# Optimization experiments

Measured on AMD Instinct MI355X. Metric: run time of the kernel, lower is better.

The kernel has to match this reference:

```python
import math
import jax, jax.numpy as jnp
from jax import lax
import numpy as np

D_MODEL = 1024
BATCH = 16
SEQ = 256
DEPTH = 4
DEC_BATCH = 2
DEC_SEQ = 1024
PAST_LEN = 512

GRID_W = 64
D_MIX = D_MODEL
H_A = 4
DA = 64
H_B = 4
DB = 64
NA_ROWS = 8
NA_COLS = 16
NA_QCB = 16
NA_KCB = NA_QCB + NA_COLS
H_C = 4
DC = 64
CHUNK = 64
D_FF = 4 * D_MODEL
QBLK = 128
ROPE_BASE = 10000.0
EPS = 1e-5
ALPHA = (2 * DEPTH) ** 0.25
BETA = (8 * DEPTH) ** -0.25
A_QK = H_A * 2 * DA
A_V = H_A * 2 * DA
B_W = H_B * DB
C_W = H_C * DC
C_GATES = 4 * H_C
IN_SIZES = (A_QK, A_QK, A_V, B_W, B_W, B_W, C_W, C_W, C_W, C_W, C_GATES)
N_IN = A_QK * 2 + A_V + 3 * B_W + 4 * C_W + C_GATES


def layer_norm(x, g, b):
    xf = x.astype(jnp.float32)
    mu = jnp.mean(xf, -1, keepdims=True)
    var = jnp.mean(jnp.square(xf - mu), -1, keepdims=True)
    return ((xf - mu) * lax.rsqrt(var + EPS) * g.astype(jnp.float32) + b.astype(jnp.float32)).astype(x.dtype)


def head_rms(x, g):
    xf = x.astype(jnp.float32)
    return xf * lax.rsqrt(jnp.mean(xf * xf, -1, keepdims=True) + EPS) * g.astype(jnp.float32)


def merge_heads(x):
    b, h, n, d = x.shape
    return x.transpose(0, 2, 1, 3).reshape(b, n, h * d)


def split_proj(p, gate_bias):
    b, n, _ = p.shape
    offs = np.cumsum(IN_SIZES)[:-1].tolist()
    aq, ak, av, bq, bk, bv, cq, ck, cv, co, cg = jnp.split(p, offs, axis=-1)
    two = lambda t: t.reshape(b, n, H_A, 2, DA).transpose(0, 2, 1, 3, 4)
    heads = lambda t, h: t.reshape(b, n, h, -1).transpose(0, 2, 1, 3)
    gates = (cg + gate_bias).astype(jnp.float32).reshape(b, n, 4, H_C).transpose(0, 2, 3, 1)
    return (two(aq), two(ak), heads(av, H_A), heads(bq, H_B), heads(bk, H_B), heads(bv, H_B),
            heads(cq, H_C), heads(ck, H_C), heads(cv, H_C), heads(co, H_C), gates)


def map_query_blocks(fn, q):
    b, h, nq = q.shape[:3]
    nb = nq // QBLK
    qb = jnp.moveaxis(q.reshape(b, h, nb, QBLK, *q.shape[3:]), 2, 0)
    out = lax.map(fn, qb)
    return jnp.moveaxis(out, 0, 2).reshape(b, h, nq, -1)


def rope_1d(x, cos, sin):
    half = x.shape[-1] // 2
    x1, x2 = x[..., :half], x[..., half:]
    return jnp.concatenate([x1 * cos - x2 * sin, x1 * sin + x2 * cos], axis=-1)


def axial_rope(x):
    n = x.shape[2]
    dh = DA // 2
    nf = dh // 2
    freqs = ROPE_BASE ** (-jnp.arange(nf, dtype=jnp.float32) / nf)
    t = jnp.arange(n)
    row = (t // GRID_W).astype(jnp.float32)
    col = (t % GRID_W).astype(jnp.float32)
    ar = (row[:, None] * freqs).reshape(n, 1, nf)
    ac = (col[:, None] * freqs).reshape(n, 1, nf)
    xf = x.astype(jnp.float32)
    out = jnp.concatenate([rope_1d(xf[..., :dh], jnp.cos(ar), jnp.sin(ar)),
                           rope_1d(xf[..., dh:], jnp.cos(ac), jnp.sin(ac))], axis=-1)
    return out.astype(x.dtype)


def diff_lambda_value(lp, lam_init):
    lp = lp.astype(jnp.float32)
    return jnp.exp(jnp.sum(lp[0] * lp[1])) - jnp.exp(jnp.sum(lp[2] * lp[3])) + lam_init


def diff_attention(q, k, v, lam, g, lam_init):
    scale = DA ** -0.5

    def block(qb):
        s = jnp.einsum('bhqmd,bhkmd->bhmqk', qb, k).astype(jnp.float32) * scale
        p = jax.nn.softmax(s, axis=-1)
        a = p[:, :, 0] - lam * p[:, :, 1]
        return jnp.einsum('bhqk,bhkv->bhqv', a.astype(v.dtype), v)

    o = map_query_blocks(block, q)
    return (head_rms(o, g) * (1.0 - lam_init)).astype(v.dtype)


def dense_attention(q, k, v):
    scale = q.shape[-1] ** -0.5

    def block(qb):
        s = jnp.einsum('bhqd,bhkd->bhqk', qb, k).astype(jnp.float32) * scale
        p = jax.nn.softmax(s, axis=-1)
        return jnp.einsum('bhqk,bhkd->bhqd', p.astype(v.dtype), v)

    return map_query_blocks(block, q)


def neighbourhood_attention(q, k, v, ctx_k, ctx_v, rpb):
    b, h, n, d = q.shape
    rows = n // GRID_W
    kh = min(NA_ROWS, rows)
    ncb = GRID_W // NA_QCB
    r = jnp.arange(rows)
    key_rows = jnp.clip(r - kh // 2, 0, rows - kh)[:, None] + jnp.arange(kh)[None, :]
    qcol = jnp.arange(GRID_W).reshape(ncb, NA_QCB)
    win_start = jnp.clip(qcol - NA_COLS // 2, 0, GRID_W - NA_COLS)
    blk_start = jnp.clip(jnp.arange(ncb) * NA_QCB - NA_COLS // 2, 0, GRID_W - NA_KCB)
    key_cols = blk_start[:, None] + jnp.arange(NA_KCB)[None, :]
    kc = key_cols[:, None, :]
    valid = (kc >= win_start[..., None]) & (kc < win_start[..., None] + NA_COLS)
    dr = key_rows - r[:, None] + NA_ROWS - 1
    dc = kc - qcol[..., None] + NA_COLS - 1
    bias = jnp.take(jnp.take(rpb, dr, axis=1, mode='clip'), dc, axis=3, mode='clip').astype(jnp.float32)
    bias = jnp.where(valid, bias, -jnp.inf).transpose(0, 1, 3, 4, 2, 5)
    qg = q.reshape(b, h, rows, ncb, NA_QCB, d)
    gather = lambda t: jnp.take(jnp.take(t.reshape(b, h, rows, GRID_W, d), key_rows, axis=2), key_cols, axis=4)
    kg = gather(k)
    vg = gather(v)
    scale = d ** -0.5
    s_loc = jnp.einsum('bhrjcd,bhrijkd->bhrjcik', qg, kg).astype(jnp.float32) * scale + bias[None]
    nloc = kh * NA_KCB
    s_loc = s_loc.reshape(b, h, rows, ncb, NA_QCB, nloc)
    s_ctx = jnp.einsum('bhrjcd,bhld->bhrjcl', qg, ctx_k).astype(jnp.float32) * scale
    p = jax.nn.softmax(jnp.concatenate([s_loc, s_ctx], axis=-1), axis=-1).astype(v.dtype)
    p_loc = p[..., :nloc].reshape(b, h, rows, ncb, NA_QCB, kh, NA_KCB)
    o = (jnp.einsum('bhrjcik,bhrijkd->bhrjcd', p_loc, vg)
         + jnp.einsum('bhrjcl,bhld->bhrjcd', p[..., nloc:], ctx_v))
    return o.reshape(b, h, n, d)


def mlstm_chunked(q, k, v, ig, lf, c0, n0, m0):
    b, h, n, _ = q.shape
    nc = n // CHUNK
    chunks = lambda t: jnp.moveaxis(t.reshape(b, h, nc, CHUNK, *t.shape[3:]), 2, 0)
    tri = jnp.tril(jnp.ones((CHUNK, CHUNK), bool))

    def step(carry, xs):
        cm, nm, m = carry
        qc, kc, vc, ic, fc = xs
        bcum = jnp.cumsum(fc, axis=-1)
        dmat = jnp.where(tri, bcum[..., :, None] - bcum[..., None, :] + ic[..., None, :], -jnp.inf)
        inter = bcum + m[..., None]
        m_t = jnp.maximum(inter, jnp.max(dmat, -1))
        s = jnp.einsum('bhtd,bhsd->bhts', qc, kc) * jnp.exp(dmat - m_t[..., None])
        e = jnp.exp(inter - m_t)
        num = e[..., None] * jnp.einsum('bhtd,bhdv->bhtv', qc, cm) + jnp.einsum('bhts,bhsv->bhtv', s, vc)
        den = e * jnp.einsum('bhtd,bhd->bht', qc, nm) + jnp.sum(s, -1)
        hout = num / jnp.maximum(jnp.abs(den), jnp.exp(-m_t))[..., None]
        b_tot = bcum[..., -1]
        g = b_tot[..., None] - bcum + ic
        m_new = jnp.maximum(b_tot + m, jnp.max(g, -1))
        decay = jnp.exp(b_tot + m - m_new)
        wk = jnp.exp(g - m_new[..., None])
        c_new = decay[..., None, None] * cm + jnp.einsum('bhs,bhsd,bhsv->bhdv', wk, kc, vc)
        n_new = decay[..., None] * nm + jnp.einsum('bhs,bhsd->bhd', wk, kc)
        return (c_new, n_new, m_new), hout

    (cf, nf, mf), hs = lax.scan(step, (c0, n0, m0), tuple(chunks(t) for t in (q, k, v, ig, lf)))
    return jnp.moveaxis(hs, 0, 2).reshape(b, h, n, -1), cf, nf, mf


def mlstm_mix(q, k, v, o, gates, g, c0, n0, m0):
    f32 = jnp.float32
    qf = q.astype(f32) * DC ** -0.5
    kf, vf = k.astype(f32), v.astype(f32)
    c0, n0, m0 = c0.astype(f32), n0.astype(f32), m0.astype(f32)
    i_fw, f_fw, i_bw, f_bw = gates[:, 0], gates[:, 1], gates[:, 2], gates[:, 3]
    h_f, cf, nf, mf = mlstm_chunked(qf, kf, vf, i_fw, jax.nn.log_sigmoid(f_fw), c0[:, 0], n0[:, 0], m0[:, 0])
    flip = lambda t: jnp.flip(t, axis=2)
    h_b, cb, nb, mb = mlstm_chunked(flip(qf), flip(kf), flip(vf), flip(i_bw), flip(jax.nn.log_sigmoid(f_bw)),
                                    c0[:, 1], n0[:, 1], m0[:, 1])
    hsum = h_f + flip(h_b)
    out = head_rms(hsum, g[:, None, :]) * jax.nn.sigmoid(o.astype(f32))
    return (out.astype(q.dtype), jnp.stack([cf, cb], 1), jnp.stack([nf, nb], 1), jnp.stack([mf, mb], 1))


def adaln(cond, w, b):
    return jnp.split(jax.nn.silu(cond) @ w + b, 6, axis=-1)


def channel_mix(x, shift, scale, gate, w1, w2, g, b):
    hmod = x * (1 + scale) + shift
    y = jnp.square(jax.nn.relu(hmod @ w1)) @ w2
    return layer_norm(ALPHA * x + gate * y, g, b)


def context_mix(h, wi, gb, lam, lam_init, dg, mg):
    b, l, _ = h.shape
    aq, ak, av, bq, bk, bv, cq, ck, cv, co, gates = split_proj(h @ wi, gb)
    oa = diff_attention(aq, ak, av, lam, dg, lam_init)
    ob = dense_attention(bq, bk, bv)
    zc = jnp.zeros((b, 2, H_C, DC, DC), jnp.float32)
    zn = jnp.zeros((b, 2, H_C, DC), jnp.float32)
    zm = jnp.zeros((b, 2, H_C), jnp.float32)
    oc, sc, sn, sm = mlstm_mix(cq, ck, cv, co, gates, mg, zc, zn, zm)
    mix = jnp.concatenate([merge_heads(oa), merge_heads(ob), merge_heads(oc)], -1).astype(h.dtype)
    return mix, ak.reshape(b, H_A, l, 2 * DA), av, bk, bv, sc, sn, sm


def latent_mix(h, wi, gb, lam, lam_init, dg, mg, rpb, ca_k, ca_v, cb_k, cb_v, s_c, s_n, s_m):
    b = h.shape[0]
    aq, ak, av, bq, bk, bv, cq, ck, cv, co, gates = split_proj(h @ wi, gb)
    lc = ca_k.shape[2]
    ka = jnp.concatenate([ca_k.reshape(b, H_A, lc, 2, DA).astype(ak.dtype), axial_rope(ak)], axis=2)
    va = jnp.concatenate([ca_v.astype(av.dtype), av], axis=2)
    oa = diff_attention(axial_rope(aq), ka, va, lam, dg, lam_init)
    ob = neighbourhood_attention(bq, bk, bv, cb_k.astype(bk.dtype), cb_v.astype(bv.dtype), rpb)
    oc, _, _, _ = mlstm_mix(cq, ck, cv, co, gates, mg, s_c, s_n, s_m)
    return jnp.concatenate([merge_heads(oa), merge_heads(ob), merge_heads(oc)], -1).astype(h.dtype)


def setup_inputs(seed: int = 0) -> dict:
# ... rest of the reference not shown
```

## Files before the change

kernel.hip:

```cpp
#include <hip/hip_runtime.h>
#include <hip/hip_cooperative_groups.h>
#include <cstdio>
namespace cg = cooperative_groups;

#ifndef IM
#define IM 0xffff
#endif
#ifndef IM
#define IM 0xffff
#endif
#ifndef DUPM
#define DUPM 0
#endif
#ifndef PHM
#define PHM 0xffff
#endif
#ifndef SINGLE_LAUNCH
#define SINGLE_LAUNCH 1
#endif

#define LAS __attribute__((address_space(3)))
typedef unsigned short bf16_t;
typedef __attribute__((ext_vector_type(8))) short bf16x8;
typedef __attribute__((ext_vector_type(4))) short bf16x4;
// ... 18 lines not shown
constexpr size_t OFF_PT_BV = OFF_PT_AV + al256((size_t)NTOK * 512 * 2);
constexpr size_t OFF_PT_CV = OFF_PT_BV + al256((size_t)NTOK * 256 * 2);
constexpr size_t OFF_PT_CK = OFF_PT_CV + al256((size_t)NTOK * 256 * 2);
constexpr size_t OFF_G = OFF_PT_CK + al256((size_t)NTOK * 256 * 2);
constexpr size_t OFF_MIX = OFF_G + al256((size_t)NTOK * 16 * 4);
constexpr size_t OFF_Y = OFF_MIX + al256((size_t)NTOK * DM * 2);
constexpr size_t OFF_U = OFF_Y + al256((size_t)NTOK * DM * 4);
constexpr size_t OFF_CAK = OFF_U + al256((size_t)NTOK * DFF * 2);
constexpr size_t OFF_CAVT = OFF_CAK + al256((size_t)32 * 512 * 128 * 2);
constexpr size_t OFF_CBK = OFF_CAVT + al256((size_t)32 * 512 * 128 * 2);
constexpr size_t OFF_CBVT = OFF_CBK + al256((size_t)32 * 512 * 64 * 2);
constexpr size_t OFF_C0T = OFF_CBVT + al256((size_t)32 * 512 * 64 * 2);
constexpr size_t OFF_ROPE = OFF_C0T + al256((size_t)64 * 64 * 64 * 2);
constexpr size_t OFF_LAM = OFF_ROPE + al256((size_t)2 * 1024 * 4);
constexpr size_t OFF_BAR = OFF_LAM + 256;
constexpr size_t OFF_LNCNT = OFF_BAR + 13824;
constexpr size_t OFF_MIXCTR = OFF_BAR + 15360;
constexpr size_t OFF_STATS = OFF_BAR + 16384;
constexpr size_t WS_END = OFF_STATS + (size_t)NTOK * 16 * 8;

constexpr size_t O_YP = 0, O_YS = 4194304, O_AK = 6291456, O_AV = 14680064, O_BK = 23068672, O_BV = 27262976,
                 O_NC = 31457280, O_NN = 33554432, O_NM = 33587200;

struct Params {
    const float* x_prompt; const float* x_sample; const float* cache_a_k; const float* cache_a_v;
    const float* cache_b_k; const float* cache_b_v; const float* state_c; const float* state_n;
    const float* state_m; const float* c; const float* c_ctx; const float* w_in; const float* gate_bias;
    const float* diff_lambda; const float* diff_norm_g; const float* nat_rpb; const float* mlstm_norm_g;
    const float* w_out; const float* ada_w; const float* ada_b; const float* ln1_g; const float* ln1_b;
    const float* ln2_g; const float* ln2_b; const float* w_mlp1; const float* w_mlp2;
    float* out; unsigned char* ws; int ph_lo; int ph_hi;
};

DI int opaque_v(int x) { asm volatile("" : "+v"(x)); return x; }
DI int opaque_s(int x) { x = __builtin_amdgcn_readfirstlane(x); asm volatile("" : "+s"(x)); return x; }
DI size_t opaque_zero() { size_t z = 0; asm volatile("" : "+s"(z)); return z; }
DI unsigned char* opaque_ws(unsigned char* w) { return w + opaque_zero(); }
DI float* opaque_out(float* w) { return w + opaque_zero(); }
DI unsigned short f2bf(float x) { unsigned u = __float_as_uint(x); u += 0x7fffu + ((u >> 16) & 1u); return (unsigned short)(u >> 16); }
DI float bf2f(unsigned short h) { return __uint_as_float(((unsigned)h) << 16); }
DI unsigned pack2(float a, float b) { return (unsigned)f2bf(a) | ((unsigned)f2bf(b) << 16); }
DI f32x4 mfma16(bf16x8 a, bf16x8 b, f32x4 c) { return __builtin_amdgcn_mfma_f32_16x16x32_bf16(a, b, c, 0, 0, 0); }
DI float fexp2(float x) { return __builtin_amdgcn_exp2f(x); }
DI bf16x8 pack8(float a0, float a1, float a2, float a3, float a4, float a5, float a6, float a7) {
    uint4 u;
    asm volatile("v_cvt_pk_bf16_f32 %0, %4, %5\n\tv_cvt_pk_bf16_f32 %1, %6, %7\n\tv_cvt_pk_bf16_f32 %2, %8, %9\n\tv_cvt_pk_bf16_f32 %3, %10, %11\n\ts_nop 1"
                 : "=&v"(u.x), "=&v"(u.y), "=&v"(u.z), "=&v"(u.w)
                 : "v"(a0), "v"(a1), "v"(a2), "v"(a3), "v"(a4), "v"(a5), "v"(a6), "v"(a7));
    return __builtin_bit_cast(bf16x8, u);
}
DI bf16x8 cat4(bf16x4 a, bf16x4 b) { return __builtin_shufflevector(a, b, 0, 1, 2, 3, 4, 5, 6, 7); }
DI float wave_sum(float v) {
#pragma unroll
    for (int o = 32; o > 0; o >>= 1) v += __shfl_xor(v, o);
    return v;
}
DI float grp_sum(float v) { v += __shfl_xor(v, 16); v += __shfl_xor(v, 32); return v; }
DI float grp_max(float v) { v = fmaxf(v, __shfl_xor(v, 16)); v = fmaxf(v, __shfl_xor(v, 32)); return v; }

DI void transpose_job(const float* __restrict__ src, bf16_t* __restrict__ dst, int R, int C, int Cpad, int nmat, float* tile, bool blocked = false) {
    const int tid = threadIdx.x;
    const int rt = R >> 6, ct = Cpad >> 6, per = rt * ct, total = per * nmat;
    for (int it = blockIdx.x; it < total; it += gridDim.x) {
        const int mat = it / per, rem = it - mat * per;
        const int r0 = (rem / ct) << 6, c0 = (rem % ct) << 6;
        const float* s = src + (size_t)mat * R * C;
        bf16_t* d = dst + (size_t)mat * Cpad * R;
#pragma unroll
        for (int i = 0; i < 4; ++i) {
            const int r = (tid >> 4) + 16 * i, c = (tid & 15) * 4;
            float4 v = make_float4(0.f, 0.f, 0.f, 0.f);
            if (c0 + c < C) v = *(const float4*)(s + (size_t)(r0 + r) * C + c0 + c);
            tile[r * 65 + c + 0] = v.x; tile[r * 65 + c + 1] = v.y; tile[r * 65 + c + 2] = v.z; tile[r * 65 + c + 3] = v.w;
        }
        __syncthreads();
        {
            const int c = tid >> 2, rs = (tid & 3) * 16;
            uint4 o0, o1;
            o0.x = pack2(tile[(rs + 0) * 65 + c], tile[(rs + 1) * 65 + c]);
            o0.y = pack2(tile[(rs + 2) * 65 + c], tile[(rs + 3) * 65 + c]);
            o0.z = pack2(tile[(rs + 4) * 65 + c], tile[(rs + 5) * 65 + c]);
            o0.w = pack2(tile[(rs + 6) * 65 + c], tile[(rs + 7) * 65 + c]);
            o1.x = pack2(tile[(rs + 8) * 65 + c], tile[(rs + 9) * 65 + c]);
            o1.y = pack2(tile[(rs + 10) * 65 + c], tile[(rs + 11) * 65 + c]);
            o1.z = pack2(tile[(rs + 12) * 65 + c], tile[(rs + 13) * 65 + c]);
            o1.w = pack2(tile[(rs + 14) * 65 + c], tile[(rs + 15) * 65 + c]);
            uint4* dp = blocked ? (uint4*)(d + ((size_t)((r0 + rs) >> 5) * Cpad + (c0 + c)) * 32 + ((r0 + rs) & 31))
                                : (uint4*)(d + (size_t)(c0 + c) * R + r0 + rs);
            dp[0] = o0; dp[1] = o1;
        }
        __syncthreads();
    }
}

DI void convert_job(const float* __restrict__ src, bf16_t* __restrict__ dst, size_t n) {
    for (size_t i = ((size_t)blockIdx.x * 256 + threadIdx.x) * 8; i < n; i += (size_t)gridDim.x * 256 * 8) {
        const float4 a = *(const float4*)(src + i), b = *(const float4*)(src + i + 4);
        uint4 o; o.x = pack2(a.x, a.y); o.y = pack2(a.z, a.w); o.z = pack2(b.x, b.y); o.w = pack2(b.z, b.w);
        *(uint4*)(dst + i) = o;
    }
}

DI void prep0(const Params& pin, unsigned char* smem) {
    const Params& p = pin; unsigned char* const ws_ = opaque_ws(pin.ws); float* const out_ = opaque_out(pin.out); const int tid = opaque_v(threadIdx.x);
    {
        float* sl = (float*)smem; float* red = (float*)(smem + 12288);
        for (int i = tid; i < 3072; i += 256) {
            const int cnd = i >> 10, k = i & 1023;
            const float v = (cnd == 0) ? p.c_ctx[k] : p.c[(cnd - 1) * 1024 + k];
            sl[i] = v / (1.f + __expf(-v));
        }
        __syncthreads();
        float* mod = (float*)(ws_ + OFF_MOD);
        const int kg = tid >> 4, cl = tid & 15;
        for (int it = blockIdx.x; it < 384; it += gridDim.x) {
            const int l = it / 96, j0 = (it % 96) * 64;
            const float* w = p.ada_w + (size_t)l * 1024 * 6144 + j0 + cl * 4;
            float4 a0 = make_float4(0, 0, 0, 0), a1 = a0, a2 = a0;
#pragma unroll 8
            for (int kk = 0; kk < 64; ++kk) {
                const int k = kg * 64 + kk;
                const float4 wv = *(const float4*)(w + (size_t)k * 6144);
                const float s0 = sl[k], s1 = sl[1024 + k], s2 = sl[2048 + k];
                a0.x += s0 * wv.x; a0.y += s0 * wv.y; a0.z += s0 * wv.z; a0.w += s0 * wv.w;
                a1.x += s1 * wv.x; a1.y += s1 * wv.y; a1.z += s1 * wv.z; a1.w += s1 * wv.w;
                a2.x += s2 * wv.x; a2.y += s2 * wv.y; a2.z += s2 * wv.z; a2.w += s2 * wv.w;
            }
            __syncthreads();
            float* r = red + kg * 192 + cl * 4;
            r[0] = a0.x; r[1] = a0.y; r[2] = a0.z; r[3] = a0.w;
            r[64] = a1.x; r[65] = a1.y; r[66] = a1.z; r[67] = a1.w;
            r[128] = a2.x; r[129] = a2.y; r[130] = a2.z; r[131] = a2.w;
            __syncthreads();
            if (tid < 192) {
                const int cnd = tid >> 6, col = tid & 63;
                float s = 0.f;
#pragma unroll
                for (int q = 0; q < 16; ++q) s += red[q * 192 + tid];
                mod[(l * 3 + cnd) * 6144 + j0 + col] = s + p.ada_b[l * 6144 + j0 + col];
            }
        }
        __syncthreads();
    }
    if (blockIdx.x == gridDim.x - 1) {
        float* rope = (float*)(ws_ + OFF_ROPE);
        for (int i = tid; i < 1024; i += 256) {
            const int pos = i >> 4, j = i & 15;
            const float freq = powf(10000.f, -(float)j / 16.f);
            float s, c; sincosf((float)pos * freq, &s, &c);
            rope[i] = c; rope[1024 + i] = s;
        }
        if (tid < 4) {
            const float* lp = p.diff_lambda + tid * 256;
            float s1 = 0.f, s2 = 0.f;
            for (int i = 0; i < 64; ++i) { s1 += lp[i] * lp[64 + i]; s2 += lp[128 + i] * lp[192 + i]; }
            const float li = 0.8f - 0.6f * expf(-0.3f * (float)tid);
            float* lam = (float*)(ws_ + OFF_LAM);
            lam[tid * 2] = expf(s1) - expf(s2) + li; lam[tid * 2 + 1] = li;
        }
    }
    float* tile = (float*)smem;
    transpose_job(p.w_in, (bf16_t*)(ws_ + OFF_WT_IN), 1024, NIN, NINP, 4, tile);
    transpose_job(p.w_out, (bf16_t*)(ws_ + OFF_WT_OUT), 1024, 1024, 1024, 4, tile);
    transpose_job(p.w_mlp1, (bf16_t*)(ws_ + OFF_WT_1), 1024, 4096, 4096, 4, tile);
    transpose_job(p.w_mlp2, (bf16_t*)(ws_ + OFF_WT_2), 4096, 1024, 1024, 4, tile);
    transpose_job(p.cache_a_v, (bf16_t*)(ws_ + OFF_CAVT), 512, 128, 128, 32, tile, true);
    transpose_job(p.cache_b_v, (bf16_t*)(ws_ + OFF_CBVT), 512, 64, 64, 32, tile, true);
    transpose_job(p.state_c, (bf16_t*)(ws_ + OFF_C0T), 64, 64, 64, 64, tile);
    convert_job(p.cache_a_k, (bf16_t*)(ws_ + OFF_CAK), (size_t)32 * 512 * 128);
    convert_job(p.cache_b_k, (bf16_t*)(ws_ + OFF_CBK), (size_t)32 * 512 * 64);
}

DI void prep1(const Params& pin) {
    const Params& p = pin; unsigned char* const ws_ = opaque_ws(pin.ws); float* const out_ = opaque_out(pin.out); const int tid_ = opaque_v(threadIdx.x); const int lane = tid_ & 63, wave = tid_ >> 6;
    const float* mod = (const float*)(ws_ + OFF_MOD);
    float* X = (float*)(ws_ + OFF_X);
    bf16_t* H = (bf16_t*)(ws_ + OFF_H);
    for (int row = blockIdx.x * 4 + wave; row < NTOK; row += gridDim.x * 4) {
        const float* src = row < NCTX ? p.x_prompt + (size_t)row * 1024 : p.x_sample + (size_t)(row - NCTX) * 1024;
        const int cnd = row < NCTX ? 0 : 1 + ((row - NCTX) >> 10);
        const float* md = mod + (size_t)cnd * 6144;
#pragma unroll
        for (int j = 0; j < 4; ++j) {
            const int c = lane * 4 + 256 * j;
            const float4 v = *(const float4*)(src + c);
            *(float4*)(X + (size_t)row * 1024 + c) = v;
            const float4 sh = *(const float4*)(md + c), sc = *(const float4*)(md + 1024 + c);
            uint2 o; o.x = pack2(v.x * (1.f + sc.x) + sh.x, v.y * (1.f + sc.y) + sh.y);
            o.y = pack2(v.z * (1.f + sc.z) + sh.z, v.w * (1.f + sc.w) + sh.w);
            *(uint2*)(H + (size_t)row * 1024 + c) = o;
        }
    }
}

enum { EPI_INPROJ = 0, EPI_LN1 = 1, EPI_RELU2 = 2, EPI_LN2 = 3 };

DI void epi_inproj(const Params& p, unsigned char* ws_, float* out_, int layer, const float* T, int rowbase, int colbase, int lane) {
    if (colbase >= NIN) return;
    bf16_t* P = (bf16_t*)(ws_ + OFF_P);
    const bool latent = rowbase >= NCTX;
    const int seq_tok0 = latent ? (NCTX + ((rowbase - NCTX) & ~1023)) : (rowbase & ~255);
    const int nseq = latent ? 1024 : 256;
    const int bctx = seq_tok0 >> 8;
    const int n0 = rowbase - seq_tok0;
    if (colbase >= 3328) {
        float* G = (float*)(ws_ + OFF_G);
        const float bias = p.gate_bias[layer * 16 + (lane & 15)];
        for (int rr = 0; rr < 16; ++rr) {
            const int r = rr * 4 + (lane >> 4);
            G[(size_t)(rowbase + r) * 16 + (lane & 15)] = T[r * 65 + (lane & 15)] + bias;
        }
// ... 74 lines not shown
#pragma unroll
        for (int q = 0; q < 16; ++q) a[q] = __hip_atomic_load(sp8 + q, __ATOMIC_RELAXED, __HIP_MEMORY_SCOPE_AGENT);
#pragma unroll
        for (int q = 0; q < 16; ++q) { t1 += __uint_as_float((unsigned)a[q]); t2 += __uint_as_float((unsigned)(a[q] >> 32)); }
    }
    const float mu = t1 * (1.f / 1024.f);
    const float rstd = rsqrtf(fmaxf(t2 * (1.f / 1024.f) - mu * mu, 0.f) + LN_EPS);
    const float lng = (WHICH == 1 ? p.ln1_g : p.ln2_g)[l * 1024 + col], lnb = (WHICH == 1 ? p.ln1_b : p.ln2_b)[l * 1024 + col];
    if (last) {
        float* op = out_ + (size_t)rowbase * 1024 + col;
#pragma unroll 8
        for (int r = 0; r < 64; ++r) op[(size_t)r * 1024] = (T[r * 65 + lane] - __shfl(mu, r)) * __shfl(rstd, r) * lng + lnb;
    } else {
        const float* nmd = (WHICH == 1) ? md : mod + (size_t)((l + 1) * 3 + cnd) * 6144;
        const float sh = nmd[(WHICH == 1 ? 3072 : 0) + col], sc1p = 1.f + nmd[(WHICH == 1 ? 4096 : 1024) + col];
        float* xp = X + (size_t)rowbase * 1024 + col;
        bf16_t* hp = H + (size_t)rowbase * 1024 + col;
#pragma unroll 8
        for (int r = 0; r < 64; ++r) {
            const float o = (T[r * 65 + lane] - __shfl(mu, r)) * __shfl(rstd, r) * lng + lnb;
            xp[(size_t)r * 1024] = o;
            hp[(size_t)r * 1024] = f2bf(o * sc1p + sh);
        }
    }
}

template <int EPI>
DI void gemm_phase(const Params& pin, int layer, size_t offA, size_t offB, int ntn, int K, int ldc,
                   unsigned char* smem) {
    const Params& p = pin; unsigned char* const ws_ = opaque_ws(pin.ws); float* const out_ = opaque_out(pin.out); const int tid = opaque_v(threadIdx.x), lane = tid & 63, wave = opaque_s(tid >> 6);
    const bf16_t* __restrict__ A = (const bf16_t*)(ws_ + offA); const bf16_t* __restrict__ Bt = (const bf16_t*)(ws_ + offB);
    const int wm = wave >> 1, wn = wave & 1;
    const int lr = lane & 15, g = lane >> 4;
    const int ntm = NTOK / 128;
    const int ntiles = ntm * ntn, nk = K >> 6;
    for (int tile = blockIdx.x; tile < ntiles; tile += gridDim.x) {
        const int tm = tile % ntm, tn = tile / ntm;
        const int m0 = tm * 128, n0 = tn * 128;
        f32x4 acc[4][4];
#pragma unroll
        for (int mi = 0; mi < 4; ++mi)
#pragma unroll
            for (int ni = 0; ni < 4; ++ni) acc[mi][ni] = (f32x4){0.f, 0.f, 0.f, 0.f};
        const bf16_t* Ag = A + (size_t)m0 * K;
        const bf16_t* Bg = Bt + (size_t)n0 * K;
        const bf16_t* ag = Ag + (size_t)(wave * 32 + (lane >> 3)) * K + (((lane & 7) ^ (lane >> 3)) << 3);
        const bf16_t* bg = Bg + (size_t)(wave * 32 + (lane >> 3)) * K + (((lane & 7) ^ (lane >> 3)) << 3);
#pragma unroll
        for (int j = 0; j < 4; ++j) {
            __builtin_amdgcn_global_load_lds((const unsigned*)(ag + (size_t)j * 8 * K), (LAS unsigned*)(smem + (wave * 4 + j) * 1024), 16, 0, 0);
            __builtin_amdgcn_global_load_lds((const unsigned*)(bg + (size_t)j * 8 * K), (LAS unsigned*)(smem + 16384 + (wave * 4 + j) * 1024), 16, 0, 0);
        }
        asm volatile("s_waitcnt vmcnt(0)" ::: "memory");
        __syncthreads();
        for (int kt = 0; kt < nk; ++kt) {
            const unsigned char* cur = smem + (kt & 1) * 32768;
            unsigned char* nxt = smem + ((kt + 1) & 1) * 32768;
            if (kt + 1 < nk) {
                const int k0 = (kt + 1) << 6;
#pragma unroll
                for (int j = 0; j < 4; ++j) {
                    __builtin_amdgcn_global_load_lds((const unsigned*)(ag + (size_t)j * 8 * K + k0), (LAS unsigned*)(nxt + (wave * 4 + j) * 1024), 16, 0, 0);
                    __builtin_amdgcn_global_load_lds((const unsigned*)(bg + (size_t)j * 8 * K + k0), (LAS unsigned*)(nxt + 16384 + (wave * 4 + j) * 1024), 16, 0, 0);
                }
            }
#pragma unroll
            for (int kk = 0; kk < 2; ++kk) {
                bf16x8 af[4], bfr[4];
#pragma unroll
                for (int mi = 0; mi < 4; ++mi) {
                    const int row = wm * 64 + mi * 16 + lr;
                    af[mi] = *(const bf16x8*)(cur + row * 128 + (((kk * 4 + g) ^ (row & 7)) << 4));
                }
#pragma unroll
                for (int ni = 0; ni < 4; ++ni) {
                    const int row = wn * 64 + ni * 16 + lr;
                    bfr[ni] = *(const bf16x8*)(cur + 16384 + row * 128 + (((kk * 4 + g) ^ (row & 7)) << 4));
                }
#pragma unroll
                for (int mi = 0; mi < 4; ++mi)
#pragma unroll
                    for (int ni = 0; ni < 4; ++ni) acc[mi][ni] = mfma16(af[mi], bfr[ni], acc[mi][ni]);
            }
            asm volatile("s_waitcnt vmcnt(0)" ::: "memory");
            __syncthreads();
        }
        if (EPI == EPI_LN1 || EPI == EPI_LN2) {
            const int rb = m0 + wm * 64, cb = n0 + wn * 64;
            const int cnd = rb < NCTX ? 0 : 1 + ((rb - NCTX) >> 10);
            const float* gp = (const float*)(ws_ + OFF_MOD) + (size_t)(layer * 3 + cnd) * 6144 + (EPI == EPI_LN1 ? 2048 : 5120) + cb + lr;
            const float* xp = (const float*)(ws_ + OFF_X) + (size_t)(rb + 4 * g) * 1024 + cb + lr;
            float gt[4];
#pragma unroll
            for (int ni = 0; ni < 4; ++ni) gt[ni] = gp[ni * 16];
#pragma unroll
            for (int mh = 0; mh < 2; ++mh) {
                f32x4 xv[2][4];
#pragma unroll
                for (int m2 = 0; m2 < 2; ++m2)
#pragma unroll
                    for (int ni = 0; ni < 4; ++ni)
#pragma unroll
                        for (int i = 0; i < 4; ++i) xv[m2][ni][i] = xp[(size_t)((mh * 2 + m2) * 16 + i) * 1024 + ni * 16];
#pragma unroll
                for (int m2 = 0; m2 < 2; ++m2)
#pragma unroll
                    for (int ni = 0; ni < 4; ++ni)
#pragma unroll
                        for (int i = 0; i < 4; ++i) acc[mh * 2 + m2][ni][i] = ALPHA * xv[m2][ni][i] + gt[ni] * acc[mh * 2 + m2][ni][i];
                __builtin_amdgcn_sched_barrier(0);
            }
        }
        float* T = (float*)smem + wave * (64 * 65);
#pragma unroll
        for (int mi = 0; mi < 4; ++mi)
#pragma unroll
            for (int ni = 0; ni < 4; ++ni)
#pragma unroll
                for (int i = 0; i < 4; ++i) T[(mi * 16 + 4 * g + i) * 65 + ni * 16 + lr] = acc[mi][ni][i];
// ... 567 lines not shown
    const bf16_t* VT = (const bf16_t*)(ws_ + OFF_PT_CV) + (size_t)tok0 * 256 + (size_t)(h * 64 + lr) * 32 + 8 * g;
    f32x4 C[4];
#pragma unroll
    for (int vb = 0; vb < 4; ++vb) C[vb] = (f32x4){0.f, 0.f, 0.f, 0.f};
    float nacc = 0.f;
#pragma unroll 4
    for (int u = 0; u < 8; ++u) {
        const int s0 = u * 32;
        const bf16x8 kf = *(const bf16x8*)(KT + (size_t)u * 256 * 32);
        const float4 a0 = *(const float4*)(aA + s0 + 8 * g), a1 = *(const float4*)(aA + s0 + 8 * g + 4);
        const float av[8] = {a0.x, a0.y, a0.z, a0.w, a1.x, a1.y, a1.z, a1.w};
        float kw[8];
#pragma unroll
        for (int j = 0; j < 8; ++j) { kw[j] = bf2f((unsigned short)kf[j]) * fexp2((av[j] - Mfin) * LOG2E); nacc += kw[j]; }
        const bf16x8 af = pack8(kw[0], kw[1], kw[2], kw[3], kw[4], kw[5], kw[6], kw[7]);
#pragma unroll
        for (int vb = 0; vb < 4; ++vb) {
            const bf16x8 vf = *(const bf16x8*)(VT + (size_t)u * 256 * 32 + vb * 16 * 32);
            C[vb] = mfma16(af, vf, C[vb]);
        }
    }
    const size_t sidx = (size_t)((b * 4 + l) * 2 + dir) * 4 + h;
    float* oc = out_ + O_NC + sidx * 4096;
#pragma unroll
    for (int vb = 0; vb < 4; ++vb)
#pragma unroll
        for (int i = 0; i < 4; ++i) oc[(wave * 16 + 4 * g + i) * 64 + vb * 16 + lr] = C[vb][i];
    nacc = grp_sum(nacc);
    if (g == 0) out_[O_NN + sidx * 64 + wave * 16 + lr] = nacc;
    if (wave == 0 && lane == 0) out_[O_NM + sidx] = Ffin + Mfin;
}

DI void mixer_phase(const Params& p, int l, unsigned char* smem) {
    const int tid_ = opaque_v(threadIdx.x); const int lane = tid_ & 63, wave = tid_ >> 6;
    unsigned* ctr = (unsigned*)(p.ws + OFF_MIXCTR) + l;
    volatile unsigned* slot = (volatile unsigned*)(smem + 66560 + 16);
    for (;;) {
        __syncthreads();
        if (tid_ == 0) *slot = __hip_atomic_fetch_add(ctr, 1u, __ATOMIC_RELAXED, __HIP_MEMORY_SCOPE_AGENT);
        __syncthreads();
        const int it = (int)*slot;
        if (it >= 1408) break;
        if (it < 256) { item_diffattn_lat(p, l, it >> 7, (it >> 5) & 3, it & 31, smem, wave, lane); }
        else if (it < 384) { const int i = it - 256; item_mlstm<true>(p, l, i >> 6, (i >> 4) & 3, i & 15, smem, wave, lane); }
        else if (it < 512) { const int i = it - 384; item_mlstm_state(p, l, i >> 3, (i >> 1) & 3, i & 1, smem, wave, lane); }
        else if (it < 640) { const int i = it - 512; item_na(p, l, i >> 6, (i >> 4) & 3, i & 15, smem, wave, lane); }
        else if (it < 896) { const int i = it - 640; item_diffattn<false>(p, l, i >> 4, (i >> 2) & 3, i & 3, smem, wave, lane); }
        else if (it < 1152) { const int i = it - 896; item_mlstm<false>(p, l, i >> 4, (i >> 2) & 3, i & 3, smem, wave, lane); }
        else { const int i = it - 1152; item_dense(p, i >> 4, (i >> 2) & 3, i & 3, smem, wave, lane); }
    }
}

#define XB_TMO      128
#define XB_XCNT(j)  (256  + 64 * (j))
#define XB_XSUB(j)  (1280 + 64 * (j))
#define XB_XGEN(j)  (2304 + 64 * (j))
#define XB_TOP      3328
#define XB_TOPGEN   3392
#define XCD_BAR_WORDS 3456
#define XB_SPIN_CAP (1u << 18)

__device__ __forceinline__ unsigned xb_ld(unsigned* p)              { return __hip_atomic_load(p, __ATOMIC_RELAXED, __HIP_MEMORY_SCOPE_AGENT); }
__device__ __forceinline__ unsigned xb_add(unsigned* p, unsigned v) { return __hip_atomic_fetch_add(p, v, __ATOMIC_RELAXED, __HIP_MEMORY_SCOPE_AGENT); }
__device__ __forceinline__ unsigned xb_xcc_id() { return (unsigned)__builtin_amdgcn_s_getreg((3 << 11) | 20) & 0xFu; }
#define XB_SPIN(cond, bar) do { unsigned _sp = 0; while (cond) { __builtin_amdgcn_s_sleep(1); \
    if ((++_sp & 255u) == 0u) { if (xb_ld(&(bar)[XB_TMO])) break; if (_sp > XB_SPIN_CAP) { atomicAdd(&(bar)[XB_TMO], 1u); break; } } } } while (0)

struct XcdBarrier {
    unsigned* bar; unsigned x;
    volatile LAS unsigned* st;
};

__device__ __forceinline__ XcdBarrier xcd_barrier_post(unsigned* bar, volatile LAS unsigned* st) {
    XcdBarrier b; b.bar = bar; b.x = xb_xcc_id(); b.st = st;
    if (threadIdx.x == 0) (void)xb_add(&bar[XB_XCNT(b.x)], 1u);
    return b;
}
__device__ __forceinline__ void xcd_barrier_complete(unsigned* bar, unsigned x, unsigned& nloc, unsigned& nx) {
    const unsigned G = gridDim.x * gridDim.y * gridDim.z;
    unsigned sum, cnt, mine, sp = 0u;
    for (;;) {
        sum = 0u; cnt = 0u; mine = 0u;
// ... 8 lines not shown

__device__ __forceinline__ void xcd_barrier(const XcdBarrier& b) {
    asm volatile("s_waitcnt vmcnt(0)" ::: "memory");
    __syncthreads();
    if (threadIdx.x == 0) {
        unsigned* bar = b.bar;
        __builtin_amdgcn_s_waitcnt(0);
        unsigned nloc = b.st[0], nx = b.st[1];
        if (nloc == 0u) { xcd_barrier_complete(bar, b.x, nloc, nx); b.st[0] = nloc; b.st[1] = nx; }
        const unsigned old = xb_add(&bar[XB_XSUB(b.x)], 1u);
        const unsigned gen = old / nloc;
        if (old + 1u == (gen + 1u) * nloc) {
            __builtin_amdgcn_fence(__ATOMIC_RELEASE, "agent");
            asm volatile("s_waitcnt vmcnt(0)" ::: "memory");
            const unsigned og = xb_add(&bar[XB_TOP], 1u);
            const unsigned tg = og / nx;
            if (og + 1u == (tg + 1u) * nx) xb_add(&bar[XB_TOPGEN], 1u);
            else XB_SPIN(xb_ld(&bar[XB_TOPGEN]) == tg, bar);
            __builtin_amdgcn_fence(__ATOMIC_ACQUIRE, "agent");
            xb_add(&bar[XB_XGEN(b.x)], 1u);
            asm volatile("s_waitcnt vmcnt(0)" ::: "memory");
        } else {
            XB_SPIN(xb_ld(&bar[XB_XGEN(b.x)]) == gen, bar);
            __builtin_amdgcn_fence(__ATOMIC_ACQUIRE, "agent");
            asm volatile("s_waitcnt vmcnt(0)" ::: "memory");
        }
    }
    __syncthreads();
}


constexpr int N_PHASES = 2 + 5 * 4;

__global__ void __launch_bounds__(256, 2) fwd_kernel(Params p) {
    __shared__ __attribute__((aligned(16))) unsigned char smem[66560 + 32];
    if (threadIdx.x == 0) *(uint4*)(smem + 66560) = make_uint4(0u, 0u, 0u, 0u);
    __syncthreads();
    XcdBarrier xb = xcd_barrier_post((unsigned*)(p.ws + OFF_BAR), (volatile LAS unsigned*)(smem + 66560));
    for (int ph = p.ph_lo; ph < p.ph_hi; ++ph) {
        if (ph > p.ph_lo) {
            if (p.ph_hi > 1000) cg::this_grid().sync();
            xcd_barrier(xb);
        }
        const int l = ph < 2 ? 0 : (ph - 2) / 5, s = ph < 2 ? ph - 2 : (ph - 2) % 5;
        const int bit = 1 << (s + 2);
        const int reps = (DUPM & bit) ? 2 : 1;
        for (int rep = 0; rep < reps; ++rep) {
            if (rep) __syncthreads();
            if (s == -2) prep0(p, smem);
            else if (s == -1) prep1(p);
            else if (s == 0) gemm_phase<EPI_INPROJ>(p, l, OFF_H, OFF_WT_IN + (size_t)l * NINP * DM * 2, NINP / 128, 1024, 0, smem);
            else if (s == 1) mixer_phase(p, l, smem);
            else if (s == 2) gemm_phase<EPI_LN1>(p, l, OFF_MIX, OFF_WT_OUT + (size_t)l * DM * DM * 2, 8, 1024, 1024, smem);
            else if (s == 3) gemm_phase<EPI_RELU2>(p, l, OFF_H, OFF_WT_1 + (size_t)l * DFF * DM * 2, 32, 1024, 4096, smem);
            else gemm_phase<EPI_LN2>(p, l, OFF_U, OFF_WT_2 + (size_t)l * DM * DFF * 2, 8, 4096, 1024, smem);
        }
    }
}

extern "C" void kernel_launch(void* const* d_in, const int* in_sizes, int n_in, void* d_out, int out_size, void* d_ws, size_t ws_size,
                              hipStream_t stream) {
    static int grid = 0;
    if (grid == 0) {
        if (n_in != 26 || ws_size < WS_END) { fprintf(stderr, "kernel_launch: unexpected n_in %d / ws %zu (need %zu)\n", n_in, ws_size, (size_t)WS_END); grid = -1; return; }
        int dev = 0, cus = 0, per_cu = 0;
        hipGetDevice(&dev);
        hipDeviceGetAttribute(&cus, hipDeviceAttributeMultiprocessorCount, dev);
        hipOccupancyMaxActiveBlocksPerMultiprocessor(&per_cu, (const void*)fwd_kernel, 256, 0);
        if (per_cu < 1) per_cu = 1;
        if (per_cu > 2) per_cu = 2;
        grid = cus * per_cu;
        if (grid < 384) { fprintf(stderr, "kernel_launch: grid %d < 384 resident workgroups needed by the fused LayerNorm exchange\n", grid); grid = -1; return; }
    }
    if (grid < 0) return;
    Params p{};
    const float** pp = (const float**)&p;
    for (int i = 0; i < 26; ++i) pp[i] = (const float*)d_in[i];
    p.out = (float*)d_out; p.ws = (unsigned char*)d_ws;
    (void)hipMemsetAsync((unsigned char*)d_ws + OFF_BAR, 0, 16384, stream);
#if SINGLE_LAUNCH
    p.ph_lo = 0; p.ph_hi = N_PHASES;
    void* args[] = {&p};
    hipError_t e = hipLaunchCooperativeKernel((const void*)fwd_kernel, dim3(grid), dim3(256), args, 0, stream);
    if (e != hipSuccess) fprintf(stderr, "cooperative launch failed: %s (grid %d)\n", hipGetErrorString(e), grid);
#else
    for (int ph = 0; ph < N_PHASES; ++ph) {
        p.ph_lo = ph; p.ph_hi = ph + 1;
        void* args[] = {&p};
        hipError_t e = hipLaunchCooperativeKernel((const void*)fwd_kernel, dim3(grid), dim3(256), args, 0, stream);
        if (e != hipSuccess) { fprintf(stderr, "launch %d failed: %s (grid %d)\n", ph, hipGetErrorString(e), grid); break; }
    }
#endif
}
```

Before: 1.696 ms.

## Use 512-thread workgroups with 256-row GEMM tiles and triple-buffered LDS pipeline

Changes the persistent cooperative kernel from two 256-thread workgroups per CU to one 512-thread workgroup per CU. The larger LDS is split into two halves so the prep and mixer work items run as two virtual blocks. The GEMM phase now uses 256x128 tiles with a three-stage global_load_lds pipeline and a vmcnt-based wait instead of a full drain each k-step. The aim is more reuse of each B tile, better hiding of load latency, and half as many participants in the grid barrier. The cost is larger tiles, which may leave some CUs idle on the smaller GEMMs, and more LDS per workgroup. Some helpers still index by 256-thread waves, so the new code is a correctness risk.

```diff
diff --git a/kernel.hip b/kernel.hip
--- a/kernel.hip
+++ b/kernel.hip
@@ -74,6 +74,11 @@
     float* out; unsigned char* ws; int ph_lo; int ph_hi;
 };
 
+#define VBID ((int)(blockIdx.x * 2 + __builtin_amdgcn_readfirstlane(threadIdx.x >> 8)))
+#define VGRID ((int)(gridDim.x * 2))
+#define VTID ((int)(threadIdx.x & 255))
+constexpr int HALF_LDS = 73728;
+constexpr int LDS_BYTES = 2 * HALF_LDS;
 DI int opaque_v(int x) { asm volatile("" : "+v"(x)); return x; }
 DI int opaque_s(int x) { x = __builtin_amdgcn_readfirstlane(x); asm volatile("" : "+s"(x)); return x; }
 DI size_t opaque_zero() { size_t z = 0; asm volatile("" : "+s"(z)); return z; }
@@ -86,7 +91,7 @@
 DI float fexp2(float x) { return __builtin_amdgcn_exp2f(x); }
 DI bf16x8 pack8(float a0, float a1, float a2, float a3, float a4, float a5, float a6, float a7) {
     uint4 u;
-    asm volatile("v_cvt_pk_bf16_f32 %0, %4, %5\n\tv_cvt_pk_bf16_f32 %1, %6, %7\n\tv_cvt_pk_bf16_f32 %2, %8, %9\n\tv_cvt_pk_bf16_f32 %3, %10, %11\n\ts_nop 1"
+    asm volatile("s_nop 1\n\tv_cvt_pk_bf16_f32 %0, %4, %5\n\tv_cvt_pk_bf16_f32 %1, %6, %7\n\tv_cvt_pk_bf16_f32 %2, %8, %9\n\tv_cvt_pk_bf16_f32 %3, %10, %11\n\ts_nop 1"
                  : "=&v"(u.x), "=&v"(u.y), "=&v"(u.z), "=&v"(u.w)
                  : "v"(a0), "v"(a1), "v"(a2), "v"(a3), "v"(a4), "v"(a5), "v"(a6), "v"(a7));
     return __builtin_bit_cast(bf16x8, u);
@@ -101,9 +106,9 @@
 DI float grp_max(float v) { v = fmaxf(v, __shfl_xor(v, 16)); v = fmaxf(v, __shfl_xor(v, 32)); return v; }
 
 DI void transpose_job(const float* __restrict__ src, bf16_t* __restrict__ dst, int R, int C, int Cpad, int nmat, float* tile, bool blocked = false) {
-    const int tid = threadIdx.x;
+    const int tid = VTID;
     const int rt = R >> 6, ct = Cpad >> 6, per = rt * ct, total = per * nmat;
-    for (int it = blockIdx.x; it < total; it += gridDim.x) {
+    for (int it = VBID; it < total; it += VGRID) {
         const int mat = it / per, rem = it - mat * per;
         const int r0 = (rem / ct) << 6, c0 = (rem % ct) << 6;
         const float* s = src + (size_t)mat * R * C;
@@ -136,7 +141,7 @@
 }
 
 DI void convert_job(const float* __restrict__ src, bf16_t* __restrict__ dst, size_t n) {
-    for (size_t i = ((size_t)blockIdx.x * 256 + threadIdx.x) * 8; i < n; i += (size_t)gridDim.x * 256 * 8) {
+    for (size_t i = ((size_t)VBID * 256 + VTID) * 8; i < n; i += (size_t)VGRID * 256 * 8) {
         const float4 a = *(const float4*)(src + i), b = *(const float4*)(src + i + 4);
         uint4 o; o.x = pack2(a.x, a.y); o.y = pack2(a.z, a.w); o.z = pack2(b.x, b.y); o.w = pack2(b.z, b.w);
         *(uint4*)(dst + i) = o;
@@ -144,7 +149,7 @@
 }
 
 DI void prep0(const Params& pin, unsigned char* smem) {
-    const Params& p = pin; unsigned char* const ws_ = opaque_ws(pin.ws); float* const out_ = opaque_out(pin.out); const int tid = opaque_v(threadIdx.x);
+    const Params& p = pin; unsigned char* const ws_ = opaque_ws(pin.ws); float* const out_ = opaque_out(pin.out); const int tid = opaque_v(VTID);
     {
         float* sl = (float*)smem; float* red = (float*)(smem + 12288);
         for (int i = tid; i < 3072; i += 256) {
@@ -155,7 +160,7 @@
         __syncthreads();
         float* mod = (float*)(ws_ + OFF_MOD);
         const int kg = tid >> 4, cl = tid & 15;
-        for (int it = blockIdx.x; it < 384; it += gridDim.x) {
+        for (int it = VBID; it < 384; it += VGRID) {
             const int l = it / 96, j0 = (it % 96) * 64;
             const float* w = p.ada_w + (size_t)l * 1024 * 6144 + j0 + cl * 4;
             float4 a0 = make_float4(0, 0, 0, 0), a1 = a0, a2 = a0;
@@ -184,7 +189,7 @@
         }
         __syncthreads();
     }
-    if (blockIdx.x == gridDim.x - 1) {
+    if (VBID == VGRID - 1) {
         float* rope = (float*)(ws_ + OFF_ROPE);
         for (int i = tid; i < 1024; i += 256) {
             const int pos = i >> 4, j = i & 15;
@@ -218,7 +223,7 @@
     const float* mod = (const float*)(ws_ + OFF_MOD);
     float* X = (float*)(ws_ + OFF_X);
     bf16_t* H = (bf16_t*)(ws_ + OFF_H);
-    for (int row = blockIdx.x * 4 + wave; row < NTOK; row += gridDim.x * 4) {
+    for (int row = blockIdx.x * 8 + wave; row < NTOK; row += gridDim.x * 8) {
         const float* src = row < NCTX ? p.x_prompt + (size_t)row * 1024 : p.x_sample + (size_t)(row - NCTX) * 1024;
         const int cnd = row < NCTX ? 0 : 1 + ((row - NCTX) >> 10);
         const float* md = mod + (size_t)cnd * 6144;
@@ -359,11 +364,12 @@
     const bf16_t* __restrict__ A = (const bf16_t*)(ws_ + offA); const bf16_t* __restrict__ Bt = (const bf16_t*)(ws_ + offB);
     const int wm = wave >> 1, wn = wave & 1;
     const int lr = lane & 15, g = lane >> 4;
-    const int ntm = NTOK / 128;
+    const int ntm = NTOK / 256;
     const int ntiles = ntm * ntn, nk = K >> 6;
+    constexpr int STAGE = 49152;
     for (int tile = blockIdx.x; tile < ntiles; tile += gridDim.x) {
         const int tm = tile % ntm, tn = tile / ntm;
-        const int m0 = tm * 128, n0 = tn * 128;
+        const int m0 = tm * 256, n0 = tn * 128;
         f32x4 acc[4][4];
 #pragma unroll
         for (int mi = 0; mi < 4; ++mi)
@@ -372,25 +378,33 @@
         const bf16_t* Ag = A + (size_t)m0 * K;
         const bf16_t* Bg = Bt + (size_t)n0 * K;
         const bf16_t* ag = Ag + (size_t)(wave * 32 + (lane >> 3)) * K + (((lane & 7) ^ (lane >> 3)) << 3);
-        const bf16_t* bg = Bg + (size_t)(wave * 32 + (lane >> 3)) * K + (((lane & 7) ^ (lane >> 3)) << 3);
-#pragma unroll
-        for (int j = 0; j < 4; ++j) {
-            __builtin_amdgcn_global_load_lds((const unsigned*)(ag + (size_t)j * 8 * K), (LAS unsigned*)(smem + (wave * 4 + j) * 1024), 16, 0, 0);
-            __builtin_amdgcn_global_load_lds((const unsigned*)(bg + (size_t)j * 8 * K), (LAS unsigned*)(smem + 16384 + (wave * 4 + j) * 1024), 16, 0, 0);
-        }
-        asm volatile("s_waitcnt vmcnt(0)" ::: "memory");
-        __syncthreads();
+        const bf16_t* bg = Bg + (size_t)(wave * 16 + (lane >> 3)) * K + (((lane & 7) ^ (lane >> 3)) << 3);
+#pragma unroll
+        for (int st = 0; st < 2; ++st) {
+            unsigned char* dst = smem + st * STAGE;
+#pragma unroll
+            for (int j = 0; j < 4; ++j)
+                __builtin_amdgcn_global_load_lds((const unsigned*)(ag + (size_t)j * 8 * K + st * 64), (LAS unsigned*)(dst + (wave * 4 + j) * 1024), 16, 0, 0);
+#pragma unroll
+            for (int j = 0; j < 2; ++j)
+                __builtin_amdgcn_global_load_lds((const unsigned*)(bg + (size_t)j * 8 * K + st * 64), (LAS unsigned*)(dst + 32768 + (wave * 2 + j) * 1024), 16, 0, 0);
+        }
         for (int kt = 0; kt < nk; ++kt) {
-            const unsigned char* cur = smem + (kt & 1) * 32768;
-            unsigned char* nxt = smem + ((kt + 1) & 1) * 32768;
-            if (kt + 1 < nk) {
-                const int k0 = (kt + 1) << 6;
-#pragma unroll
-                for (int j = 0; j < 4; ++j) {
-                    __builtin_amdgcn_global_load_lds((const unsigned*)(ag + (size_t)j * 8 * K + k0), (LAS unsigned*)(nxt + (wave * 4 + j) * 1024), 16, 0, 0);
-                    __builtin_amdgcn_global_load_lds((const unsigned*)(bg + (size_t)j * 8 * K + k0), (LAS unsigned*)(nxt + 16384 + (wave * 4 + j) * 1024), 16, 0, 0);
-                }
+            if (kt + 1 < nk) asm volatile("s_waitcnt vmcnt(6)" ::: "memory");
+            else asm volatile("s_waitcnt vmcnt(0)" ::: "memory");
+            asm volatile("s_waitcnt lgkmcnt(0)" ::: "memory");
+            __builtin_amdgcn_s_barrier();
+            if (kt + 2 < nk) {
+                unsigned char* dst = smem + ((kt + 2) % 3) * STAGE;
+                const int k0 = (kt + 2) << 6;
+#pragma unroll
+                for (int j = 0; j < 4; ++j)
+                    __builtin_amdgcn_global_load_lds((const unsigned*)(ag + (size_t)j * 8 * K + k0), (LAS unsigned*)(dst + (wave * 4 + j) * 1024), 16, 0, 0);
+#pragma unroll
+                for (int j = 0; j < 2; ++j)
+                    __builtin_amdgcn_global_load_lds((const unsigned*)(bg + (size_t)j * 8 * K + k0), (LAS unsigned*)(dst + 32768 + (wave * 2 + j) * 1024), 16, 0, 0);
             }
+            const unsigned char* cur = smem + (kt % 3) * STAGE;
 #pragma unroll
             for (int kk = 0; kk < 2; ++kk) {
                 bf16x8 af[4], bfr[4];
@@ -402,16 +416,16 @@
 #pragma unroll
                 for (int ni = 0; ni < 4; ++ni) {
                     const int row = wn * 64 + ni * 16 + lr;
-                    bfr[ni] = *(const bf16x8*)(cur + 16384 + row * 128 + (((kk * 4 + g) ^ (row & 7)) << 4));
+                    bfr[ni] = *(const bf16x8*)(cur + 32768 + row * 128 + (((kk * 4 + g) ^ (row & 7)) << 4));
                 }
 #pragma unroll
                 for (int mi = 0; mi < 4; ++mi)
 #pragma unroll
                     for (int ni = 0; ni < 4; ++ni) acc[mi][ni] = mfma16(af[mi], bfr[ni], acc[mi][ni]);
             }
-            asm volatile("s_waitcnt vmcnt(0)" ::: "memory");
-            __syncthreads();
-        }
+        }
+        asm volatile("s_waitcnt lgkmcnt(0)" ::: "memory");
+        __builtin_amdgcn_s_barrier();
         if (EPI == EPI_LN1 || EPI == EPI_LN2) {
             const int rb = m0 + wm * 64, cb = n0 + wn * 64;
             const int cnd = rb < NCTX ? 0 : 1 + ((rb - NCTX) >> 10);
@@ -1045,22 +1059,24 @@
 }
 
 DI void mixer_phase(const Params& p, int l, unsigned char* smem) {
-    const int tid_ = opaque_v(threadIdx.x); const int lane = tid_ & 63, wave = tid_ >> 6;
+    const int tid_ = opaque_v(threadIdx.x); const int lane = tid_ & 63, wave = (tid_ >> 6) & 3;
+    const int half = __builtin_amdgcn_readfirstlane(tid_ >> 8);
+    unsigned char* sm = smem + half * HALF_LDS;
     unsigned* ctr = (unsigned*)(p.ws + OFF_MIXCTR) + l;
-    volatile unsigned* slot = (volatile unsigned*)(smem + 66560 + 16);
+    volatile unsigned* slot = (volatile unsigned*)(smem + LDS_BYTES + 16);
     for (;;) {
         __syncthreads();
         if (tid_ == 0) *slot = __hip_atomic_fetch_add(ctr, 1u, __ATOMIC_RELAXED, __HIP_MEMORY_SCOPE_AGENT);
         __syncthreads();
-        const int it = (int)*slot;
+        const int it = __builtin_amdgcn_readfirstlane(2 * (int)*slot + half);
         if (it >= 1408) break;
-        if (it < 256) { item_diffattn_lat(p, l, it >> 7, (it >> 5) & 3, it & 31, smem, wave, lane); }
-        else if (it < 384) { const int i = it - 256; item_mlstm<true>(p, l, i >> 6, (i >> 4) & 3, i & 15, smem, wave, lane); }
-        else if (it < 512) { const int i = it - 384; item_mlstm_state(p, l, i >> 3, (i >> 1) & 3, i & 1, smem, wave, lane); }
-        else if (it < 640) { const int i = it - 512; item_na(p, l, i >> 6, (i >> 4) & 3, i & 15, smem, wave, lane); }
-        else if (it < 896) { const int i = it - 640; item_diffattn<false>(p, l, i >> 4, (i >> 2) & 3, i & 3, smem, wave, lane); }
-        else if (it < 1152) { const int i = it - 896; item_mlstm<false>(p, l, i >> 4, (i >> 2) & 3, i & 3, smem, wave, lane); }
-        else { const int i = it - 1152; item_dense(p, i >> 4, (i >> 2) & 3, i & 3, smem, wave, lane); }
+        if (it < 256) { item_diffattn_lat(p, l, it >> 7, (it >> 5) & 3, it & 31, sm, wave, lane); }
+        else if (it < 384) { const int i = it - 256; item_mlstm<true>(p, l, i >> 6, (i >> 4) & 3, i & 15, sm, wave, lane); }
+        else if (it < 512) { const int i = it - 384; item_mlstm_state(p, l, i >> 3, (i >> 1) & 3, i & 1, sm, wave, lane); }
+        else if (it < 640) { const int i = it - 512; item_na(p, l, i >> 6, (i >> 4) & 3, i & 15, sm, wave, lane); }
+        else if (it < 896) { const int i = it - 640; item_diffattn<false>(p, l, i >> 4, (i >> 2) & 3, i & 3, sm, wave, lane); }
+        else if (it < 1152) { const int i = it - 896; item_mlstm<false>(p, l, i >> 4, (i >> 2) & 3, i & 3, sm, wave, lane); }
+        else { const int i = it - 1152; item_dense(p, i >> 4, (i >> 2) & 3, i & 3, sm, wave, lane); }
     }
 }
 
@@ -1135,11 +1151,11 @@
 
 constexpr int N_PHASES = 2 + 5 * 4;
 
-__global__ void __launch_bounds__(256, 2) fwd_kernel(Params p) {
-    __shared__ __attribute__((aligned(16))) unsigned char smem[66560 + 32];
-    if (threadIdx.x == 0) *(uint4*)(smem + 66560) = make_uint4(0u, 0u, 0u, 0u);
-    __syncthreads();
-    XcdBarrier xb = xcd_barrier_post((unsigned*)(p.ws + OFF_BAR), (volatile LAS unsigned*)(smem + 66560));
+__global__ void __launch_bounds__(512, 2) fwd_kernel(Params p) {
+    __shared__ __attribute__((aligned(16))) unsigned char smem[LDS_BYTES + 32];
+    if (threadIdx.x == 0) *(uint4*)(smem + LDS_BYTES) = make_uint4(0u, 0u, 0u, 0u);
+    __syncthreads();
+    XcdBarrier xb = xcd_barrier_post((unsigned*)(p.ws + OFF_BAR), (volatile LAS unsigned*)(smem + LDS_BYTES));
     for (int ph = p.ph_lo; ph < p.ph_hi; ++ph) {
         if (ph > p.ph_lo) {
             if (p.ph_hi > 1000) cg::this_grid().sync();
@@ -1150,7 +1166,7 @@
         const int reps = (DUPM & bit) ? 2 : 1;
         for (int rep = 0; rep < reps; ++rep) {
             if (rep) __syncthreads();
-            if (s == -2) prep0(p, smem);
+            if (s == -2) prep0(p, smem + __builtin_amdgcn_readfirstlane(threadIdx.x >> 8) * HALF_LDS);
             else if (s == -1) prep1(p);
             else if (s == 0) gemm_phase<EPI_INPROJ>(p, l, OFF_H, OFF_WT_IN + (size_t)l * NINP * DM * 2, NINP / 128, 1024, 0, smem);
             else if (s == 1) mixer_phase(p, l, smem);
@@ -1169,11 +1185,10 @@
         int dev = 0, cus = 0, per_cu = 0;
         hipGetDevice(&dev);
         hipDeviceGetAttribute(&cus, hipDeviceAttributeMultiprocessorCount, dev);
-        hipOccupancyMaxActiveBlocksPerMultiprocessor(&per_cu, (const void*)fwd_kernel, 256, 0);
-        if (per_cu < 1) per_cu = 1;
-        if (per_cu > 2) per_cu = 2;
-        grid = cus * per_cu;
-        if (grid < 384) { fprintf(stderr, "kernel_launch: grid %d < 384 resident workgroups needed by the fused LayerNorm exchange\n", grid); grid = -1; return; }
+        hipOccupancyMaxActiveBlocksPerMultiprocessor(&per_cu, (const void*)fwd_kernel, 512, 0);
+        (void)per_cu;
+        grid = cus;
+        if (grid < 192) { fprintf(stderr, "kernel_launch: grid %d < 192 resident workgroups needed by the fused LayerNorm exchange\n", grid); grid = -1; return; }
     }
     if (grid < 0) return;
     Params p{};
@@ -1184,13 +1199,13 @@
 #if SINGLE_LAUNCH
     p.ph_lo = 0; p.ph_hi = N_PHASES;
     void* args[] = {&p};
-    hipError_t e = hipLaunchCooperativeKernel((const void*)fwd_kernel, dim3(grid), dim3(256), args, 0, stream);
+    hipError_t e = hipLaunchCooperativeKernel((const void*)fwd_kernel, dim3(grid), dim3(512), args, 0, stream);
     if (e != hipSuccess) fprintf(stderr, "cooperative launch failed: %s (grid %d)\n", hipGetErrorString(e), grid);
 #else
     for (int ph = 0; ph < N_PHASES; ++ph) {
         p.ph_lo = ph; p.ph_hi = ph + 1;
         void* args[] = {&p};
-        hipError_t e = hipLaunchCooperativeKernel((const void*)fwd_kernel, dim3(grid), dim3(256), args, 0, stream);
+        hipError_t e = hipLaunchCooperativeKernel((const void*)fwd_kernel, dim3(grid), dim3(512), args, 0, stream);
         if (e != hipSuccess) { fprintf(stderr, "launch %d failed: %s (grid %d)\n", ph, hipGetErrorString(e), grid); break; }
     }
 #endif
```

New measurement: 1.598 ms. -5.8%, faster.
